# Kernel optimization log

Measured on AMD Instinct MI355X. Metric: run time of the kernel, lower is better.

The kernel has to match this reference:

```python
"""One inference step of a 2-layer interleaved hybrid decoder: layer 0 = gated multi-scale retention (RetNet), layer 1 = gated Mamba-2 SSD mixer. Each layer: x + Mixer(RMSNorm(x)); final RMSNorm. Same weights serve a prompt group and a sample group.

Inputs:
  x_prompt   (BATCH, SEQ, D_MODEL)         positions 0..SEQ-1, fresh sequences (zero initial state)
  x_sample   (DEC_BATCH, DEC_SEQ, D_MODEL)  positions PAST_LEN..PAST_LEN+DEC_SEQ-1
  state_ret  (N_RET_LAYERS, DEC_BATCH, RET_HEADS, RET_DK, RET_DV)   retention recurrent state
  state_ssm  (N_SSM_LAYERS, DEC_BATCH, SSM_HEADS, SSM_DSTATE, SSM_HEADDIM)  SSD state (N x P per head)
  state_conv (N_SSM_LAYERS, DEC_BATCH, SSM_CONV-1, SSM_CONVDIM)  last (width-1) pre-conv x/B/C rows
  followed by the weights.
Output tuple (y_prompt, y_sample, ret_prompt, ret_sample, ssm_prompt, ssm_sample, conv_prompt, conv_sample):
  y_prompt    (BATCH, SEQ, D_MODEL)
  y_sample    (DEC_BATCH, DEC_SEQ, D_MODEL)
  ret_prompt  (N_RET_LAYERS, BATCH, RET_HEADS, RET_DK, RET_DV)
  ret_sample  (N_RET_LAYERS, DEC_BATCH, RET_HEADS, RET_DK, RET_DV)
  ssm_prompt  (N_SSM_LAYERS, BATCH, SSM_HEADS, SSM_DSTATE, SSM_HEADDIM)
  ssm_sample  (N_SSM_LAYERS, DEC_BATCH, SSM_HEADS, SSM_DSTATE, SSM_HEADDIM)
  conv_prompt (N_SSM_LAYERS, BATCH, SSM_CONV-1, SSM_CONVDIM)
  conv_sample (N_SSM_LAYERS, DEC_BATCH, SSM_CONV-1, SSM_CONVDIM)
"""
import math
import jax, jax.numpy as jnp
from jax import lax

D_MODEL = 1024
BATCH = 8
SEQ = 2048
DEPTH = 2
DEC_BATCH = 128
DEC_SEQ = 8
PAST_LEN = 16384

N_MIXERS = 2
N_RET_LAYERS = (DEPTH + 1) // 2
N_SSM_LAYERS = DEPTH // 2
RET_HEADS = 4
RET_DK = D_MODEL // RET_HEADS
RET_DV = 2 * RET_DK
RET_VW = RET_HEADS * RET_DV
RET_IN = 2 * RET_HEADS * RET_DK + 2 * RET_VW
SSM_DINNER = 2 * D_MODEL
SSM_HEADDIM = 64
SSM_HEADS = SSM_DINNER // SSM_HEADDIM
SSM_GROUPS = 8
SSM_DSTATE = 128
SSM_CONV = 4
SSM_CONVDIM = SSM_DINNER + 2 * SSM_GROUPS * SSM_DSTATE
SSM_IN = 2 * SSM_DINNER + 2 * SSM_GROUPS * SSM_DSTATE + SSM_HEADS
CHUNK = 128
ROPE_BASE = 10000.0
EPS = 1e-6


def _rms(x, axis=-1):
    xf = x.astype(jnp.float32)
    return xf * lax.rsqrt(jnp.mean(xf * xf, axis=axis, keepdims=True) + EPS)


def rmsnorm(x, g):
    return (_rms(x) * g.astype(jnp.float32)).astype(x.dtype)


def rope(x, pos):
    half = x.shape[-1] // 2
    freqs = ROPE_BASE ** (-jnp.arange(half, dtype=jnp.float32) / half)
    ang = pos.astype(jnp.float32)[:, None] * freqs[None, :]
    cos = jnp.cos(ang)[None, :, None, :]
    sin = jnp.sin(ang)[None, :, None, :]
    xf = x.astype(jnp.float32)
    x1, x2 = xf[..., :half], xf[..., half:]
    return jnp.concatenate([x1 * cos - x2 * sin, x1 * sin + x2 * cos], axis=-1).astype(x.dtype)


def chunked_linear_recurrence(q, k, v, log_a, s0):
    """Exact chunkwise form of S_t = a_t S_{t-1} + k_t^T v_t, o_t = q_t S_t.
    q, k (B, L, H, dk); v (B, L, H, dv); log_a (B, L, H); s0 (B, H, dk, dv)."""
    b, L, h, dk = q.shape
    dv = v.shape[-1]
    c = CHUNK if L % CHUNK == 0 else L
    n = L // c

    def to_chunks(t):
        return jnp.moveaxis(t.astype(jnp.float32).reshape((b, n, c) + t.shape[2:]), 1, 0)

    qs, ks, vs, las = to_chunks(q), to_chunks(k), to_chunks(v), to_chunks(log_a)
    mask = jnp.tril(jnp.ones((c, c), dtype=bool))

    def step(s, inp):
        qc, kc, vc, lac = inp
        cum = jnp.cumsum(lac, axis=1)
        cum_t = jnp.moveaxis(cum, 1, 2)
        diff = cum_t[..., :, None] - cum_t[..., None, :]
        decay = jnp.exp(jnp.where(mask, diff, -jnp.inf))
        scores = jnp.einsum('bihd,bjhd->bhij', qc, kc) * decay
        intra = jnp.einsum('bhij,bjhe->bihe', scores, vc)
        cross = jnp.einsum('bihd,bhde->bihe', qc, s) * jnp.exp(cum)[..., None]
        tail = jnp.exp(cum[:, -1:, :] - cum)
        s_new = jnp.exp(cum[:, -1, :])[..., None, None] * s + jnp.einsum('bjhd,bjh,bjhe->bhde', kc, tail, vc)
        return s_new, intra + cross

    s_fin, out = lax.scan(step, s0.astype(jnp.float32), (qs, ks, vs, las))
    out = jnp.moveaxis(out, 0, 1).reshape(b, L, h, dv)
    return out.astype(v.dtype), s_fin.astype(s0.dtype)


def retention_layer(h, s0, pos, w_in, head_norm, w_out):
    b, L, _ = h.shape
    proj = h @ w_in
    qk = RET_HEADS * RET_DK
    q = proj[..., :qk].reshape(b, L, RET_HEADS, RET_DK)
    k = proj[..., qk:2 * qk].reshape(b, L, RET_HEADS, RET_DK)
    v = proj[..., 2 * qk:2 * qk + RET_VW].reshape(b, L, RET_HEADS, RET_DV)
    gate = proj[..., 2 * qk + RET_VW:]
    q = rope(q, pos)
    k = rope(k, pos) * (RET_DK ** -0.5)
    log_gamma = jnp.log(1.0 - 2.0 ** (-5.0 - jnp.arange(RET_HEADS, dtype=jnp.float32)))
    log_a = jnp.broadcast_to(log_gamma, (b, L, RET_HEADS))
    o, s_new = chunked_linear_recurrence(q, k, v, log_a, s0)
    o = (_rms(o).reshape(b, L, RET_VW) * head_norm.astype(jnp.float32)).astype(h.dtype)
    return (o * jax.nn.silu(gate)) @ w_out, s_new


def trunk(x, ret_states, ssm_states, conv_states, pos, ret_norm, ret_w_in, ret_head_norm, ret_w_out,
          ssm_norm, ssm_w_in, ssm_conv_w, ssm_conv_b, ssm_dt_bias, ssm_a_log, ssm_d, ssm_gate_norm,
          ssm_w_out, final_norm):
    h = x
    ret_new, ssm_new, conv_new = [], [], []
    for i in range(DEPTH):
        j = i // N_MIXERS
        if i % N_MIXERS == 0:
            out, s = retention_layer(rmsnorm(h, ret_norm[j]), ret_states[j], pos,
                                     ret_w_in[j], ret_head_norm[j], ret_w_out[j])
            ret_new.append(s)
        else:
            out, s, cv = ssd_layer_full(rmsnorm(h, ssm_norm[j]), ssm_states[j], conv_states[j],
                                        ssm_w_in[j], ssm_conv_w[j], ssm_conv_b[j], ssm_dt_bias[j],
                                        ssm_a_log[j], ssm_d[j], ssm_gate_norm[j], ssm_w_out[j])
            ssm_new.append(s)
            conv_new.append(cv)
        h = h + out
    return rmsnorm(h, final_norm), jnp.stack(ret_new), jnp.stack(ssm_new), jnp.stack(conv_new)


def ssd_layer_full(h, s0, conv0, w_in, conv_w, conv_b, dt_bias, a_log, d_skip, gate_norm, w_out):
    b, L, _ = h.shape
    proj = h @ w_in
    z = proj[..., :SSM_DINNER]
    xbc = proj[..., SSM_DINNER:SSM_DINNER + SSM_CONVDIM]
    dt_raw = proj[..., SSM_DINNER + SSM_CONVDIM:]
    xpad = jnp.concatenate([conv0.astype(xbc.dtype), xbc], axis=1)
    conv = conv_b
    for w in range(SSM_CONV):
        conv = conv + xpad[:, w:w + L] * conv_w[w]
    xbc_c = jax.nn.silu(conv)
    new_conv = xpad[:, L:]
    gn = SSM_GROUPS * SSM_DSTATE
    rep = SSM_HEADS // SSM_GROUPS
    xs = xbc_c[..., :SSM_DINNER].reshape(b, L, SSM_HEADS, SSM_HEADDIM)
    bm = jnp.repeat(xbc_c[..., SSM_DINNER:SSM_DINNER + gn].reshape(b, L, SSM_GROUPS, SSM_DSTATE), rep, axis=2)
    cm = jnp.repeat(xbc_c[..., SSM_DINNER + gn:].reshape(b, L, SSM_GROUPS, SSM_DSTATE), rep, axis=2)
    dt = jax.nn.softplus(dt_raw.astype(jnp.float32) + dt_bias.astype(jnp.float32))
    log_a = dt * (-jnp.exp(a_log.astype(jnp.float32)))
    v = xs * dt[..., None].astype(xs.dtype)
    y, s_new = chunked_linear_recurrence(cm, bm, v, log_a, s0)
    y = (y + xs * d_skip[:, None]).reshape(b, L, SSM_DINNER)
    g = y * jax.nn.silu(z)
    g = _rms(g.reshape(b, L, SSM_GROUPS, SSM_DINNER // SSM_GROUPS)).reshape(b, L, SSM_DINNER)
    g = (g * gate_norm.astype(jnp.float32)).astype(h.dtype)
    return g @ w_out, s_new, new_conv


def setup_inputs(seed: int = 0) -> dict:
    key = jax.random.key(seed)
    ks = jax.random.split(key, 24)
    nr, ns = N_RET_LAYERS, N_SSM_LAYERS
    f32 = jnp.float32
    dt0 = jnp.exp(jax.random.uniform(ks[17], (ns, SSM_HEADS), f32) * (math.log(0.1) - math.log(0.001)) + math.log(0.001))
    return {
        "x_prompt": jax.random.normal(ks[0], (BATCH, SEQ, D_MODEL), f32),
        "x_sample": jax.random.normal(ks[1], (DEC_BATCH, DEC_SEQ, D_MODEL), f32),
        "state_ret": 0.1 * jax.random.normal(ks[2], (nr, DEC_BATCH, RET_HEADS, RET_DK, RET_DV), f32),
        "state_ssm": 0.1 * jax.random.normal(ks[3], (ns, DEC_BATCH, SSM_HEADS, SSM_DSTATE, SSM_HEADDIM), f32),
        "state_conv": jax.random.normal(ks[4], (ns, DEC_BATCH, SSM_CONV - 1, SSM_CONVDIM), f32),
        "ret_norm": 1.0 + 0.02 * jax.random.normal(ks[5], (nr, D_MODEL), f32),
        "ret_w_in": jax.random.normal(ks[6], (nr, D_MODEL, RET_IN), f32) * D_MODEL ** -0.5,
        "ret_head_norm": 1.0 + 0.02 * jax.random.normal(ks[7], (nr, RET_VW), f32),
        "ret_w_out": jax.random.normal(ks[8], (nr, RET_VW, D_MODEL), f32) * RET_VW ** -0.5,
        "ssm_norm": 1.0 + 0.02 * jax.random.normal(ks[9], (ns, D_MODEL), f32),
        "ssm_w_in": jax.random.normal(ks[10], (ns, D_MODEL, SSM_IN), f32) * D_MODEL ** -0.5,
        "ssm_conv_w": jax.random.normal(ks[11], (ns, SSM_CONV, SSM_CONVDIM), f32) * SSM_CONV ** -0.5,
        "ssm_conv_b": 0.01 * jax.random.normal(ks[12], (ns, SSM_CONVDIM), f32),
        "ssm_dt_bias": dt0 + jnp.log(-jnp.expm1(-dt0)),
        "ssm_a_log": jnp.log(jax.random.uniform(ks[13], (ns, SSM_HEADS), f32, 1.0, 16.0)),
        "ssm_d": 1.0 + 0.02 * jax.random.normal(ks[14], (ns, SSM_HEADS), f32),
        "ssm_gate_norm": 1.0 + 0.02 * jax.random.normal(ks[15], (ns, SSM_DINNER), f32),
        "ssm_w_out": jax.random.normal(ks[16], (ns, SSM_DINNER, D_MODEL), f32) * SSM_DINNER ** -0.5,
        "final_norm": 1.0 + 0.02 * jax.random.normal(ks[18], (D_MODEL,), f32),
    }


def reference(x_prompt, x_sample, state_ret, state_ssm, state_conv, ret_norm, ret_w_in, ret_head_norm,
              ret_w_out, ssm_norm, ssm_w_in, ssm_conv_w, ssm_conv_b, ssm_dt_bias, ssm_a_log, ssm_d,
              ssm_gate_norm, ssm_w_out, final_norm):
    weights = (ret_norm, ret_w_in, ret_head_norm, ret_w_out, ssm_norm, ssm_w_in, ssm_conv_w, ssm_conv_b,
               ssm_dt_bias, ssm_a_log, ssm_d, ssm_gate_norm, ssm_w_out, final_norm)
    bp = x_prompt.shape[0]
    dt = x_prompt.dtype
    ret0 = jnp.zeros((N_RET_LAYERS, bp, RET_HEADS, RET_DK, RET_DV), dt)
    ssm0 = jnp.zeros((N_SSM_LAYERS, bp, SSM_HEADS, SSM_DSTATE, SSM_HEADDIM), dt)
    conv0 = jnp.zeros((N_SSM_LAYERS, bp, SSM_CONV - 1, SSM_CONVDIM), dt)
    pos_p = jnp.arange(x_prompt.shape[1], dtype=jnp.int32)
    pos_s = PAST_LEN + jnp.arange(x_sample.shape[1], dtype=jnp.int32)
    y_prompt, ret_p, ssm_p, conv_p = trunk(x_prompt, ret0, ssm0, conv0, pos_p, *weights)
    y_sample, ret_s, ssm_s, conv_s = trunk(x_sample, state_ret, state_ssm, state_conv, pos_s, *weights)
    return (y_prompt, y_sample, ret_p, ret_s, ssm_p, ssm_s, conv_p, conv_s)
```

## Files before the change

### kernel.hip

```cpp
#include <hip/hip_runtime.h>
#include <hip/hip_cooperative_groups.h>
#include <stdint.h>
#include <stdio.h>
namespace cg = cooperative_groups;

typedef __attribute__((ext_vector_type(8))) short bf16x8;
typedef __attribute__((ext_vector_type(4))) short s16x4;
typedef __attribute__((ext_vector_type(4))) float f32x4;
typedef unsigned short u16;
typedef __attribute__((ext_vector_type(4))) unsigned int u32x4;
typedef __attribute__((ext_vector_type(2))) unsigned int u32x2;

#define NTHR 512
#define T_TOK 17408
#define NPROMPT 16384
#define LDS_BYTES 143360

constexpr size_t OFF_WT0 = 0;
constexpr size_t OFF_WT1 = OFF_WT0 + (size_t)6144 * 1024 * 2;
constexpr size_t OFF_WT2 = OFF_WT1 + (size_t)1024 * 2048 * 2;
constexpr size_t OFF_WT3 = OFF_WT2 + (size_t)6272 * 1024 * 2;
constexpr size_t OFF_ROPE = OFF_WT3 + (size_t)1024 * 2048 * 2;
constexpr size_t OFF_H = OFF_ROPE + (size_t)2056 * 128 * 8;
constexpr size_t OFF_PROJ = OFF_H + (size_t)T_TOK * 1024 * 2;
constexpr size_t OFF_A2 = OFF_PROJ + (size_t)T_TOK * 6144 * 2;
constexpr size_t OFF_PARTS = OFF_A2 + (size_t)T_TOK * 2048 * 2;
constexpr size_t OFF_X1 = OFF_PARTS + (size_t)T_TOK * 64 * 4;
constexpr size_t OFF_X2 = OFF_X1 + (size_t)T_TOK * 1024 * 4;
constexpr size_t OFF_XBCC = OFF_X2 + (size_t)T_TOK * 1024 * 4;
constexpr size_t OFF_DTRAW = OFF_XBCC + (size_t)T_TOK * 4096 * 2;
constexpr size_t OFF_DT = OFF_DTRAW + (size_t)T_TOK * 32 * 4;
constexpr size_t OFF_CUM = OFF_DT + (size_t)T_TOK * 32 * 4;
constexpr size_t OFF_BAR = OFF_CUM + (size_t)T_TOK * 32 * 4;

constexpr size_t OUT_Y = 0;
constexpr size_t OUT_RETP = 17825792;
constexpr size_t OUT_RETS = 22020096;
constexpr size_t OUT_SSMP = 89128960;
constexpr size_t OUT_SSMS = 91226112;
constexpr size_t OUT_CONVP = 124780544;
constexpr size_t OUT_CONVS = 124878848;

struct Params {
  const float *x_prompt, *x_sample, *state_ret, *state_ssm, *state_conv, *ret_norm, *ret_w_in, *ret_head_norm,
      *ret_w_out, *ssm_norm, *ssm_w_in, *ssm_conv_w, *ssm_conv_b, *ssm_dt_bias, *ssm_a_log, *ssm_d, *ssm_gate_norm,
      *ssm_w_out, *final_norm;
  float* out;
  unsigned char* ws;
  long long phase_lo, phase_hi, dup, tidx, wv;
};

typedef __bf16 bf16x2_t __attribute__((ext_vector_type(2)));
typedef float f32x2_t __attribute__((ext_vector_type(2)));
__device__ __forceinline__ u16 f2bf(float f) {
  __bf16 r = (__bf16)f;
  return __builtin_bit_cast(u16, r);
}
__device__ __forceinline__ float bf2f(u16 h) { return __uint_as_float(((uint32_t)h) << 16); }
__device__ __forceinline__ uint32_t pack2(float a, float b) {
  f32x2_t v = {a, b};
  bf16x2_t r = __builtin_convertvector(v, bf16x2_t);
  return __builtin_bit_cast(uint32_t, r);
}
__device__ __forceinline__ float silu(float x) { return x * __builtin_amdgcn_rcpf(1.0f + __expf(-x)); }
__device__ __forceinline__ float row16_sum(float v) {
  v += __builtin_bit_cast(float, __builtin_amdgcn_update_dpp(0, __builtin_bit_cast(int, v), 0xB1, 0xF, 0xF, true));
  v += __builtin_bit_cast(float, __builtin_amdgcn_update_dpp(0, __builtin_bit_cast(int, v), 0x4E, 0xF, 0xF, true));
  v += __builtin_bit_cast(float, __builtin_amdgcn_update_dpp(0, __builtin_bit_cast(int, v), 0x124, 0xF, 0xF, true));
  v += __builtin_bit_cast(float, __builtin_amdgcn_update_dpp(0, __builtin_bit_cast(int, v), 0x128, 0xF, 0xF, true));
  return v;
}
__device__ __forceinline__ float wave_sum(float v) {
#pragma unroll
  for (int o = 32; o > 0; o >>= 1) v += __shfl_xor(v, o);
  return v;
}
__device__ __forceinline__ const float* xrow(const Params& p, int r) {
  return r < NPROMPT ? p.x_prompt + (size_t)r * 1024 : p.x_sample + (size_t)(r - NPROMPT) * 1024;
// ... 108 lines not shown
  }
}

template <int MODE>
__device__ void phase_norm(const Params& p, const float* __restrict__ X, const float* __restrict__ gain, const int rep) {
  const int tid = (int)p.tidx, lane = tid & 63, w = (int)p.wv;
  u16* H = (u16*)(p.ws + OFF_H);
  for (int row0 = blockIdx.x * 8 + w; row0 < T_TOK * rep; row0 += gridDim.x * 8) {
    const int row = row0 % T_TOK;
    const float* xr = X + (size_t)row * 1024;
    float4 v[4];
    float ss = 0.f;
#pragma unroll
    for (int i = 0; i < 4; ++i) {
      v[i] = *(const float4*)(xr + i * 256 + lane * 4);
      ss += v[i].x * v[i].x + v[i].y * v[i].y + v[i].z * v[i].z + v[i].w * v[i].w;
    }
    ss = wave_sum(ss);
    float rstd = rsqrtf(ss * (1.0f / 1024.0f) + 1e-6f);
#pragma unroll
    for (int i = 0; i < 4; ++i) {
      float4 gg = *(const float4*)(gain + i * 256 + lane * 4);
      if (MODE == 0) {
        u32x2 o;
        o.x = pack2(v[i].x * rstd * gg.x, v[i].y * rstd * gg.y);
        o.y = pack2(v[i].z * rstd * gg.z, v[i].w * rstd * gg.w);
        *(u32x2*)(H + (size_t)row * 1024 + i * 256 + lane * 4) = o;
      } else {
        float4 o = make_float4(v[i].x * rstd * gg.x, v[i].y * rstd * gg.y, v[i].z * rstd * gg.z, v[i].w * rstd * gg.w);
        *(float4*)(p.out + OUT_Y + (size_t)row * 1024 + i * 256 + lane * 4) = o;
      }
    }
  }
}

template <int EPI, int NH>
__device__ void gemm_phase(const Params& p, const u16* __restrict__ A, const u16* __restrict__ Bt, const int K, const int NT,
                           const float* __restrict__ resid, float* __restrict__ outf, unsigned char* smem, const int rep,
                           const int mtiles, const int nt0 = 0, const bool rev = false) {
  constexpr int BM = 256, BN = 128, BK = 64, LR = 144;
  constexpr int BUFB = (BM + BN) * LR;
  float* rstdS = (float*)(smem + 2 * BUFB);
  const int tid = (int)p.tidx, lane = tid & 63, w = (int)p.wv;
  const int wm = w >> 1, wn = w & 1, l15 = lane & 15, g = lane >> 4;
  const int KT = K / BK;
  const int ntiles = mtiles * NT;
  const float* parts = (const float*)(p.ws + OFF_PARTS);
  const int srow = tid >> 3, skc = tid & 7;

  for (int tile0 = rev ? (int)(gridDim.x - 1 - blockIdx.x) : (int)blockIdx.x; tile0 < ntiles * rep; tile0 += gridDim.x) {
    const int tile = tile0 % ntiles;
    const int mt = tile / NT, nt = tile - mt * NT + nt0;
    const int m0 = mt * BM, n0 = nt * BN;
    if (NH > 0) {
      for (int idx = tid; idx < BM * NH; idx += NTHR) {
        int row = idx / NH, h = idx % NH;
        const float* pp = parts + (size_t)(m0 + row) * 64 + h * (64 / NH);
        float s = 0.f;
#pragma unroll
        for (int q = 0; q < 64 / NH; ++q) s += pp[q];
        rstdS[idx] = rsqrtf(s / (float)(K / NH) + 1e-6f);
      }
    }
    u32x4 ra[4], rb[2];
    const u16* ap = A + (size_t)(m0 + srow) * K + skc * 8;
    const u16* bp = Bt + (size_t)(n0 + srow) * K + skc * 8;
#pragma unroll
    for (int i = 0; i < 4; ++i) ra[i] = *(const u32x4*)(ap + (size_t)(64 * i) * K);
#pragma unroll
    for (int i = 0; i < 2; ++i) rb[i] = *(const u32x4*)(bp + (size_t)(64 * i) * K);
    {
      unsigned char* base = smem;
#pragma unroll
      for (int i = 0; i < 4; ++i) *(u32x4*)(base + (srow + 64 * i) * LR + skc * 16) = ra[i];
#pragma unroll
      for (int i = 0; i < 2; ++i) *(u32x4*)(base + BM * LR + (srow + 64 * i) * LR + skc * 16) = rb[i];
    }
    __syncthreads();

    f32x4 acc[4][4];
    f32x4 accT[4][4];
#pragma unroll
    for (int i = 0; i < 4; ++i)
#pragma unroll
      for (int j = 0; j < 4; ++j) {
        acc[i][j] = (f32x4){0.f, 0.f, 0.f, 0.f};
        accT[i][j] = (f32x4){0.f, 0.f, 0.f, 0.f};
      }

    for (int kt = 0; kt < KT; ++kt) {
      const bool more = (kt + 1 < KT);
      if (more) {
#pragma unroll
        for (int i = 0; i < 4; ++i) ra[i] = *(const u32x4*)(ap + (size_t)(64 * i) * K + (kt + 1) * BK);
#pragma unroll
        for (int i = 0; i < 2; ++i) rb[i] = *(const u32x4*)(bp + (size_t)(64 * i) * K + (kt + 1) * BK);
      }
      const unsigned char* abase = smem + (kt & 1) * BUFB + (wm * 64 + l15) * LR + g * 16;
      const unsigned char* bbase = smem + (kt & 1) * BUFB + BM * LR + (wn * 64 + l15) * LR + g * 16;
#pragma unroll
      for (int ks = 0; ks < 2; ++ks) {
        bf16x8 af[4], bfr[4];
#pragma unroll
        for (int mf = 0; mf < 4; ++mf) af[mf] = *(const bf16x8*)(abase + mf * 16 * LR + ks * 64);
#pragma unroll
        for (int nf = 0; nf < 4; ++nf) bfr[nf] = *(const bf16x8*)(bbase + nf * 16 * LR + ks * 64);
#pragma unroll
        for (int mf = 0; mf < 4; ++mf)
#pragma unroll
          for (int nf = 0; nf < 4; ++nf)
            acc[mf][nf] = __builtin_amdgcn_mfma_f32_16x16x32_bf16(af[mf], bfr[nf], acc[mf][nf], 0, 0, 0);
      }
      if (NH > 0) {
        const int per = KT / NH;
        if (((kt + 1) % per) == 0) {
          const int h = (kt + 1) / per - 1;
#pragma unroll
          for (int mf = 0; mf < 4; ++mf)
#pragma unroll
            for (int r = 0; r < 4; ++r) {
              float s = rstdS[(wm * 64 + mf * 16 + 4 * g + r) * NH + h];
#pragma unroll
              for (int nf = 0; nf < 4; ++nf) {
                accT[mf][nf][r] += s * acc[mf][nf][r];
                acc[mf][nf][r] = 0.f;
              }
            }
        }
      }
      if (more) {
        unsigned char* base = smem + ((kt + 1) & 1) * BUFB;
#pragma unroll
        for (int i = 0; i < 4; ++i) *(u32x4*)(base + (srow + 64 * i) * LR + skc * 16) = ra[i];
#pragma unroll
        for (int i = 0; i < 2; ++i) *(u32x4*)(base + BM * LR + (srow + 64 * i) * LR + skc * 16) = rb[i];
      }
      __syncthreads();
    }

#pragma unroll
    for (int mf = 0; mf < 4; ++mf) {
      __builtin_amdgcn_sched_barrier(0);
      float rvv[4][4];
      if (EPI == 1) {
#pragma unroll
        for (int r = 0; r < 4; ++r) {
          const int row = m0 + wm * 64 + mf * 16 + 4 * g + r;
#pragma unroll
          for (int nf = 0; nf < 4; ++nf) {
            const int col = n0 + wn * 64 + nf * 16 + l15;
            rvv[r][nf] = resid ? resid[(size_t)row * 1024 + col] : xrow(p, row)[col];
          }
        }
      }
#pragma unroll
      for (int r = 0; r < 4; ++r) {
        const int row = m0 + wm * 64 + mf * 16 + 4 * g + r;
        if (EPI == 0) {
          u16* proj = (u16*)(p.ws + OFF_PROJ) + (size_t)row * 6144;
          if (n0 < 2048) {
            const float2* rope = (const float2*)(p.ws + OFF_ROPE);
            const int pi = row < NPROMPT ? (row & 2047) : 2048 + ((row - NPROMPT) & 7);
#pragma unroll
            for (int np = 0; np < 2; ++np) {
              const int pc = n0 + wn * 64 + np * 32;
              const int i = ((pc & 255) >> 5) * 16 + l15;
              const float2 cs = rope[pi * 128 + i];
              const float x1 = acc[mf][2 * np][r], x2 = acc[mf][2 * np + 1][r];
              float y1 = x1 * cs.x - x2 * cs.y, y2 = x1 * cs.y + x2 * cs.x;
              if (pc >= 1024) { y1 *= 0.0625f; y2 *= 0.0625f; }
              const int f1 = (pc & ~255) + i;
              proj[f1] = f2bf(y1);
              proj[f1 + 128] = f2bf(y2);
            }
          } else {
#pragma unroll
            for (int nf = 0; nf < 4; ++nf) proj[n0 + wn * 64 + nf * 16 + l15] = f2bf(acc[mf][nf][r]);
          }
        } else if (EPI == 1) {
#pragma unroll
          for (int nf = 0; nf < 4; ++nf) {
            const int col = n0 + wn * 64 + nf * 16 + l15;
            const float a = (NH > 0) ? accT[mf][nf][r] : acc[mf][nf][r];
            outf[(size_t)row * 1024 + col] = rvv[r][nf] + a;
          }
        } else {
          u16* proj = (u16*)(p.ws + OFF_PROJ) + (size_t)row * 6144;
          float* dtraw = (float*)(p.ws + OFF_DTRAW) + (size_t)row * 32;
          float* cvo = nullptr;
          if (row < NPROMPT) {
            const int t = row & 2047;
            if (t >= 2045) cvo = p.out + OUT_CONVP + ((size_t)(row >> 11) * 3 + (t - 2045)) * 4096;
          } else {
            const int rs = row - NPROMPT, t = rs & 7;
            if (t >= 5) cvo = p.out + OUT_CONVS + ((size_t)(rs >> 3) * 3 + (t - 5)) * 4096;
          }
#pragma unroll
          for (int nf = 0; nf < 4; ++nf) {
            const int col = n0 + wn * 64 + nf * 16 + l15;
            const float a = acc[mf][nf][r];
            if (col < 6144) {
              proj[col] = f2bf(a);
              if (col >= 2048 && cvo) cvo[col - 2048] = a;
            } else if (col < 6176) {
              dtraw[col - 6144] = a;
            }
          }
        }
      }
    }
  }
}


template <int NH>
__device__ void gemm_sample_rows(const Params& p, const u16* __restrict__ A, const u16* __restrict__ Bt,
                                 const float* __restrict__ resid, float* __restrict__ outf, unsigned char* smem, const int rep) {
  constexpr int K = 2048, RS = 65;
  float* red = (float*)smem;
  float* rstdS = red + 8 * 64 * RS;
  const int tid = (int)p.tidx, lane = tid & 63, w = (int)p.wv, l15 = lane & 15, g = lane >> 4;
  const float* parts = (const float*)(p.ws + OFF_PARTS);
  for (int item0 = blockIdx.x; item0 < 256 * rep; item0 += gridDim.x) {
    const int item = item0 & 255;
    const int m0 = NPROMPT + (item >> 4) * 64, n0 = (item & 15) * 64;
    for (int idx = tid; idx < 64 * NH; idx += NTHR) {
      const int row = idx / NH, h = idx % NH;
      const float* pp = parts + (size_t)(m0 + row) * 64 + h * (64 / NH);
      float sm = 0.f;
#pragma unroll
      for (int q = 0; q < 64 / NH; ++q) sm += pp[q];
      rstdS[idx] = rsqrtf(sm / (float)(K / NH) + 1e-6f);
    }
    f32x4 acc[4][4];
#pragma unroll
    for (int i = 0; i < 4; ++i)
#pragma unroll
      for (int j = 0; j < 4; ++j) acc[i][j] = (f32x4){0.f, 0.f, 0.f, 0.f};
    const u16* ap = A + (size_t)(m0 + l15) * K + w * 256 + 8 * g;
    const u16* bp = Bt + (size_t)(n0 + l15) * K + w * 256 + 8 * g;
// ... 132 lines not shown
      LDB(B0, 0, 0); SCHED; LDA(At, 0, 0); STAGE(SA(1, 1), A, brow + HALF, t + 1);
      WAIT_L(8); BAR; WAIT_L(0); MMA(0, 0, At, B0); BAR; SCHED;
      LDB(B1, 0, 1); STAGE(SB(0, 0), Bt, bcol, t + 2);
      BAR; WAIT_L(0); MMA(0, 1, At, B1); BAR;
      LDA(At, 0, 1); STAGE(SA(0, 0), A, brow, t + 2);
      BAR; WAIT_L(0); MMA(1, 0, At, B0); BAR; SCHED;
      STAGE(SB(0, 1), Bt, bcol + HALF, t + 2);
      WAIT_V(6); BAR; MMA(1, 1, At, B1); BAR;
      LDB(B0, 1, 0); SCHED; LDA(At, 1, 0); STAGE(SA(0, 1), A, brow + HALF, t + 2);
      WAIT_L(8); BAR; WAIT_L(0); MMA(0, 0, At, B0); BAR; SCHED;
      LDB(B1, 1, 1); STAGE(SB(1, 0), Bt, bcol, t + 3);
      BAR; WAIT_L(0); MMA(0, 1, At, B1); BAR;
      LDA(At, 1, 1); STAGE(SA(1, 0), A, brow, t + 3);
      BAR; WAIT_L(0); MMA(1, 0, At, B0); BAR; SCHED;
      STAGE(SB(1, 1), Bt, bcol + HALF, t + 3);
      WAIT_V(6); BAR; MMA(1, 1, At, B1); BAR;
    }
    {
      LDB(B0, 0, 0); LDA(At, 0, 0); STAGE(SA(1, 1), A, brow + HALF, nt - 1);
      BAR; WAIT_L(0); MMA(0, 0, At, B0); BAR; SCHED;
      LDB(B1, 0, 1); BAR; WAIT_L(0); MMA(0, 1, At, B1); BAR; SCHED;
      LDA(At, 0, 1); WAIT_V(4); BAR; WAIT_L(0); MMA(1, 0, At, B0); MMA(1, 1, At, B1); BAR; SCHED;
    }
    {
      LDB(B0, 1, 0); LDA(At, 1, 0); WAIT_V(2); BAR; WAIT_L(0); MMA(0, 0, At, B0); BAR; SCHED;
      LDB(B1, 1, 1); WAIT_V(0); BAR; WAIT_L(0); MMA(0, 1, At, B1); BAR; SCHED;
      LDA(At, 1, 1); BAR; WAIT_L(0); MMA(1, 0, At, B0); MMA(1, 1, At, B1); BAR; SCHED;
    }
    if (wr == 0) BAR;

    u16* projb = (u16*)(p.ws + OFF_PROJ);
#pragma unroll
    for (int ai = 0; ai < 2; ++ai)
#pragma unroll
      for (int m = 0; m < 4; ++m) {
        if (EPI == 0 && bcol < 2048) {
          const float2* rope = (const float2*)(p.ws + OFF_ROPE);
#pragma unroll
          for (int bj = 0; bj < 2; ++bj) {
            __builtin_amdgcn_sched_barrier(0);
            const int pc = bcol + bj * HALF + wc * 32;
            const int i = ((pc & 255) >> 5) * 16 + fr;
            const int f1 = (pc & ~255) + i;
            float2 csv[4];
#pragma unroll
            for (int j = 0; j < 4; ++j) {
              const int row = brow + ai * HALF + wr * 64 + m * 16 + fq * 4 + j;
              const int pi = row < NPROMPT ? (row & 2047) : 2048 + ((row - NPROMPT) & 7);
              csv[j] = rope[pi * 128 + i];
            }
#pragma unroll
            for (int j = 0; j < 4; ++j) {
              const int row = brow + ai * HALF + wr * 64 + m * 16 + fq * 4 + j;
              u16* proj = projb + (size_t)row * 6144;
              const float2 cs = csv[j];
              const float x1 = acc[ai][bj][m][0][j], x2 = acc[ai][bj][m][1][j];
              float y1 = x1 * cs.x - x2 * cs.y, y2 = x1 * cs.y + x2 * cs.x;
              if (pc >= 1024) { y1 *= 0.0625f; y2 *= 0.0625f; }
              proj[f1] = f2bf(y1);
              proj[f1 + 128] = f2bf(y2);
            }
          }
        } else {
#pragma unroll
          for (int j = 0; j < 4; ++j) {
            __builtin_amdgcn_sched_barrier(0);
            const int row = brow + ai * HALF + wr * 64 + m * 16 + fq * 4 + j;
            u16* proj = projb + (size_t)row * 6144;
            float* cvo = nullptr;
            if (EPI == 2 && bcol >= 2048) {
              if (row < NPROMPT) {
                const int t = row & 2047;
                if (t >= 2045) cvo = p.out + OUT_CONVP + ((size_t)(row >> 11) * 3 + (t - 2045)) * 4096;
              } else {
                const int rs = row - NPROMPT, t = rs & 7;
                if (t >= 5) cvo = p.out + OUT_CONVS + ((size_t)(rs >> 3) * 3 + (t - 5)) * 4096;
              }
            }
#pragma unroll
            for (int bj = 0; bj < 2; ++bj)
#pragma unroll
              for (int n = 0; n < 2; ++n) {
                const int col = bcol + bj * HALF + wc * 32 + n * 16 + fr;
                const float a = acc[ai][bj][m][n][j];
                proj[col] = f2bf(a);
                if (EPI == 2 && cvo) cvo[col - 2048] = a;
              }
          }
        }
      }
  }
#undef SA
#undef SB
#undef STAGE
#undef LDA
#undef LDB
#undef MMA
#undef WAIT_V
#undef WAIT_L
#undef BAR
#undef SCHED
}

__device__ __forceinline__ void unpack8(const u32x4 u, float* xv) {
  xv[0] = bf2f((u16)(u.x & 0xffff)); xv[1] = bf2f((u16)(u.x >> 16));
  xv[2] = bf2f((u16)(u.y & 0xffff)); xv[3] = bf2f((u16)(u.y >> 16));
  xv[4] = bf2f((u16)(u.z & 0xffff)); xv[5] = bf2f((u16)(u.z >> 16));
  xv[6] = bf2f((u16)(u.w & 0xffff)); xv[7] = bf2f((u16)(u.w >> 16));
}

__device__ void phase_conv(const Params& p, unsigned char* smem, const int rep) {
  const int tid = (int)p.tidx;
  const float* dtraw = (const float*)(p.ws + OFF_DTRAW);
  float* dtv = (float*)(p.ws + OFF_DT);
  float* cumv = (float*)(p.ws + OFF_CUM);
  {
    float* laS = (float*)smem;
    const int tok = tid >> 3, h0 = (tid & 7) * 4;
    const float4 bias = *(const float4*)(p.ssm_dt_bias + h0);
    const float4 al = *(const float4*)(p.ssm_a_log + h0);
    const float4 an = make_float4(-expf(al.x), -expf(al.y), -expf(al.z), -expf(al.w));
    for (int sc = blockIdx.x; sc < 384; sc += gridDim.x) {
      int row0, len;
      if (sc < 256) { row0 = sc * 64; len = 64; } else { row0 = NPROMPT + (sc - 256) * 8; len = 8; }
      if (tok < len) {
        const float4 x = *(const float4*)(dtraw + (size_t)(row0 + tok) * 32 + h0);
        float4 dt;
        { float v = x.x + bias.x; dt.x = v > 20.f ? v : log1pf(expf(v)); }
        { float v = x.y + bias.y; dt.y = v > 20.f ? v : log1pf(expf(v)); }
        { float v = x.z + bias.z; dt.z = v > 20.f ? v : log1pf(expf(v)); }
        { float v = x.w + bias.w; dt.w = v > 20.f ? v : log1pf(expf(v)); }
        *(float4*)(dtv + (size_t)(row0 + tok) * 32 + h0) = dt;
        *(float4*)(laS + tok * 32 + h0) = make_float4(dt.x * an.x, dt.y * an.y, dt.z * an.z, dt.w * an.w);
      }
      __syncthreads();
      if (tok < len) {
        float4 c = make_float4(0.f, 0.f, 0.f, 0.f);
        for (int t = 0; t <= tok; ++t) {
          const float4 v = *(const float4*)(laS + t * 32 + h0);
          c.x += v.x; c.y += v.y; c.z += v.z; c.w += v.w;
        }
        *(float4*)(cumv + (size_t)(row0 + tok) * 32 + h0) = c;
      }
      __syncthreads();
    }
  }
  const u16* proj = (const u16*)(p.ws + OFF_PROJ);
  u16* xbcc = (u16*)(p.ws + OFF_XBCC);
  const int gtid = blockIdx.x * NTHR + tid;
  const int ch0 = (gtid & 511) * 8, rb = gtid >> 9;
  float wgt[4][8], bs[8];
#pragma unroll
  for (int wv = 0; wv < 4; ++wv) {
    const float4 w0 = *(const float4*)(p.ssm_conv_w + (size_t)wv * 4096 + ch0);
    const float4 w1 = *(const float4*)(p.ssm_conv_w + (size_t)wv * 4096 + ch0 + 4);
    wgt[wv][0] = w0.x; wgt[wv][1] = w0.y; wgt[wv][2] = w0.z; wgt[wv][3] = w0.w;
    wgt[wv][4] = w1.x; wgt[wv][5] = w1.y; wgt[wv][6] = w1.z; wgt[wv][7] = w1.w;
  }
  {
    const float4 b0 = *(const float4*)(p.ssm_conv_b + ch0), b1 = *(const float4*)(p.ssm_conv_b + ch0 + 4);
    bs[0] = b0.x; bs[1] = b0.y; bs[2] = b0.z; bs[3] = b0.w; bs[4] = b1.x; bs[5] = b1.y; bs[6] = b1.z; bs[7] = b1.w;
  }
  const int rows_per = T_TOK / (int)(gridDim.x * NTHR / 512);
  for (int rr = 0; rr < rep; ++rr) {
    float hm3[8], hm2[8], hm1[8];
    const int rbeg = rb * rows_per;
    u32x4 cur[4], nxt[4];
#pragma unroll
    for (int q = 0; q < 4; ++q) cur[q] = *(const u32x4*)(proj + (size_t)(rbeg + q) * 6144 + 2048 + ch0);
    for (int r4 = 0; r4 < rows_per; r4 += 4) {
#pragma unroll
      for (int q = 0; q < 4; ++q) {
        nxt[q] = cur[q];
        if (r4 + 4 + q < rows_per) nxt[q] = *(const u32x4*)(proj + (size_t)(rbeg + r4 + 4 + q) * 6144 + 2048 + ch0);
      }
#pragma unroll
      for (int q4 = 0; q4 < 4; ++q4) {
        const int r = r4 + q4;
        const int row = rbeg + r;
        const bool samp = row >= NPROMPT;
        const int t = samp ? ((row - NPROMPT) & 7) : (row & 2047);
        const int b = samp ? ((row - NPROMPT) >> 3) : (row >> 11);
        if (r == 0 || t == 0) {
#pragma unroll
          for (int k = 1; k <= 3; ++k) {
            float hv[8];
            if (t - k >= 0) {
              unpack8(*(const u32x4*)(proj + (size_t)(row - k) * 6144 + 2048 + ch0), hv);
            } else if (samp) {
              const float* sp = p.state_conv + ((size_t)b * 3 + (t - k + 3)) * 4096 + ch0;
              const float4 s0 = *(const float4*)sp, s1 = *(const float4*)(sp + 4);
              hv[0] = s0.x; hv[1] = s0.y; hv[2] = s0.z; hv[3] = s0.w; hv[4] = s1.x; hv[5] = s1.y; hv[6] = s1.z; hv[7] = s1.w;
            } else {
#pragma unroll
              for (int q = 0; q < 8; ++q) hv[q] = 0.f;
            }
#pragma unroll
            for (int q = 0; q < 8; ++q) {
              if (k == 1) hm1[q] = hv[q];
              if (k == 2) hm2[q] = hv[q];
              if (k == 3) hm3[q] = hv[q];
            }
          }
        }
        float xc[8], o[8];
        unpack8(cur[q4], xc);
#pragma unroll
        for (int q = 0; q < 8; ++q) {
          const float a = bs[q] + hm3[q] * wgt[0][q] + hm2[q] * wgt[1][q] + hm1[q] * wgt[2][q] + xc[q] * wgt[3][q];
          o[q] = silu(a);
          hm3[q] = hm2[q]; hm2[q] = hm1[q]; hm1[q] = xc[q];
        }
        u32x4 ov;
        ov.x = pack2(o[0], o[1]); ov.y = pack2(o[2], o[3]); ov.z = pack2(o[4], o[5]); ov.w = pack2(o[6], o[7]);
        *(u32x4*)(xbcc + (size_t)row * 4096 + ch0) = ov;
      }
#pragma unroll
      for (int q = 0; q < 4; ++q) cur[q] = nxt[q];
    }
  }
}

template <int DK, int MODE>
__device__ void rec_prompt_item(const Params& p, const int item, unsigned char* smem) {
  constexpr int QS = (DK + 16) * 2;
  constexpr int VS = 160, PS = 144;
  constexpr int MF = DK / 128;
  constexpr int KS = DK / 32;
  constexpr int NQ = DK / 64;
  constexpr int CPR = DK / 8;
  unsigned char* Qs = smem;
  unsigned char* Ks = Qs + 64 * QS;
  unsigned char* STs = Ks + 64 * QS;
  unsigned char* Vs = STs + 64 * QS;
  unsigned char* Vts = Vs + 64 * VS;
  unsigned char* Ps = Vts + 64 * VS;
  float* cumS = (float*)(Ps + 64 * PS);
  float* uS = cumS + 64;

  const int tid = (int)p.tidx, lane = tid & 63, w = tid >> 6;
  const int l15 = lane & 15, g = lane >> 4;
  const int b = item >> 5;
  const int h = (MODE == 0) ? ((item >> 3) & 3) : (item & 31);
  const int s = (MODE == 0) ? (item & 7) : 0;
  const int row0 = b * 2048;

  const u16* src;
  int sstride, qcol, kcol, vcol;
  if (MODE == 0) {
    src = (const u16*)(p.ws + OFF_PROJ); sstride = 6144;
    qcol = h * 256; kcol = 1024 + h * 256; vcol = 2048 + h * 512 + s * 64;
  } else {
    src = (const u16*)(p.ws + OFF_XBCC); sstride = 4096;
    qcol = 3072 + (h >> 2) * 128; kcol = 2048 + (h >> 2) * 128; vcol = h * 64;
  }
  const float* dtv = (const float*)(p.ws + OFF_DT);
  const float* cumv = (const float*)(p.ws + OFF_CUM);
  const float lg = (MODE == 0) ? logf(1.0f - exp2f(-5.0f - (float)h)) : 0.f;

  const int vrow = tid >> 3, vkc = tid & 7;
  const int jt = tid & 63;

  constexpr int NSET = (MODE == 1) ? 2 : 1;
  u32x4 rq[2][NQ], rk[2][NQ], rv[2];
  float pcj[2] = {0.f, 0.f}, puj[2] = {1.f, 1.f}, pclast[2] = {0.f, 0.f}, pct[2] = {0.f, 0.f}, put[2] = {1.f, 1.f};
  u16 gz[2][2][4];
  const u16* gsrc = (const u16*)(p.ws + OFF_PROJ);
  const int gcol = (MODE == 0) ? (4096 + h * 512 + s * 64) : (h * 64);
  const int fi = w >> 1, fe0 = 2 * (w & 1);
  const int fis = (int)p.wv >> 1, fe0s = 2 * ((int)p.wv & 1);
  const int dw = w * (DK / 8);

#define PF_ISSUE(SET, RBASE)                                                                       \
  {                                                                                                \
    const int rb_ = (RBASE);                                                                       \
    _Pragma("unroll") for (int i = 0; i < NQ; ++i) {                                               \
      int c_ = tid + NTHR * i, rr_ = c_ / CPR, kc_ = c_ % CPR;                                     \
      rq[SET][i] = *(const u32x4*)(src + (size_t)(rb_ + rr_) * sstride + qcol + kc_ * 8);          \
      rk[SET][i] = *(const u32x4*)(src + (size_t)(rb_ + rr_) * sstride + kcol + kc_ * 8);          \
    }                                                                                              \
    rv[SET] = *(const u32x4*)(src + (size_t)(rb_ + vrow) * sstride + vcol + vkc * 8);              \
    if (MODE == 1) {                                                                               \
      pcj[SET] = cumv[(size_t)(rb_ + vrow) * 32 + h]; puj[SET] = dtv[(size_t)(rb_ + vrow) * 32 + h]; \
      pclast[SET] = cumv[(size_t)(rb_ + 63) * 32 + h];                                             \
      pct[SET] = cumv[(size_t)(rb_ + jt) * 32 + h]; put[SET] = dtv[(size_t)(rb_ + jt) * 32 + h];   \
    }                                                                                              \
    _Pragma("unroll") for (int x = 0; x < 2; ++x)                                                  \
      _Pragma("unroll") for (int r = 0; r < 4; ++r)                                                \
        gz[SET][x][r] = gsrc[(size_t)(rb_ + 16 * fi + 4 * g + r) * 6144 + gcol + 16 * (fe0 + x) + l15]; \
  }

  f32x4 S[MF][4];
#pragma unroll
  for (int i = 0; i < MF; ++i)
#pragma unroll
    for (int j = 0; j < 4; ++j) S[i][j] = (f32x4){0.f, 0.f, 0.f, 0.f};

  float gnv[2];
  const float dsk = (MODE == 1) ? p.ssm_d[h] : 0.f;
#pragma unroll
  for (int x = 0; x < 2; ++x) {
    const int e = 16 * (fe0 + x) + l15;
    gnv[x] = (MODE == 0) ? p.ret_head_norm[h * 512 + s * 64 + e] : p.ssm_gate_norm[h * 64 + e];
  }

  PF_ISSUE(0, row0)
  if (NSET == 2) PF_ISSUE(1, row0 + 64)

  for (int c2 = 0; c2 < 32; c2 += 2) {
#pragma unroll
   for (int par2 = 0; par2 < 2; ++par2) {
    const int par = par2 & (NSET - 1);
    const int c = c2 + par2;
    const int r0 = row0 + c * 64;
#pragma unroll
    for (int i = 0; i < NQ; ++i) {
      int cc = tid + NTHR * i, rr = cc / CPR, kc = cc % CPR;
      *(u32x4*)(Qs + rr * QS + kc * 16) = rq[par][i];
      *(u32x4*)(Ks + rr * QS + kc * 16) = rk[par][i];
    }
    {
      const u32x4 rvv = rv[par];
      *(u32x4*)(Vs + vrow * VS + vkc * 16) = rvv;
      float cj, uj, cl;
      if (MODE == 0) { cj = (float)(vrow + 1) * lg; uj = 1.f; cl = 64.f * lg; } else { cj = pcj[par]; uj = puj[par]; cl = pclast[par]; }
      const float wj = uj * __expf(cl - cj);
      u32x4 o;
      o.x = pack2(bf2f((u16)(rvv.x & 0xffff)) * wj, bf2f((u16)(rvv.x >> 16)) * wj);
      o.y = pack2(bf2f((u16)(rvv.y & 0xffff)) * wj, bf2f((u16)(rvv.y >> 16)) * wj);
      o.z = pack2(bf2f((u16)(rvv.z & 0xffff)) * wj, bf2f((u16)(rvv.z >> 16)) * wj);
      o.w = pack2(bf2f((u16)(rvv.w & 0xffff)) * wj, bf2f((u16)(rvv.w >> 16)) * wj);
      *(u32x4*)(Vts + vrow * VS + vkc * 16) = o;
    }
    if (tid < 64) {
      if (MODE == 0) { cumS[tid] = (float)(tid + 1) * lg; uS[tid] = 1.f; } else { cumS[tid] = pct[par]; uS[tid] = put[par]; }
    }
#pragma unroll
    for (int mf = 0; mf < MF; ++mf)
#pragma unroll
      for (int nf = 0; nf < 4; ++nf) {
        u32x2 o;
        o.x = pack2(S[mf][nf][0], S[mf][nf][1]);
// ... 104 lines not shown
          aout[(size_t)(r0 + i) * 2048 + ocol] = f2bf(val);
        }
      }
#pragma unroll
      for (int r = 0; r < 4; ++r) {
        const float v = row16_sum(ss[r]);
        if (l15 == 0) {
          const int i = 16 * fi + 4 * g + r;
          const int slot = (MODE == 0) ? (h * 16 + s * 2 + (w & 1)) : ((h >> 2) * 8 + (h & 3) * 2 + (w & 1));
          parts[(size_t)(r0 + i) * 64 + slot] = v;
        }
      }
    }
    __syncthreads();
   }
  }
#undef PF_ISSUE
  {
    float* so;
    int pitch;
    if (MODE == 0) { so = p.out + OUT_RETP + ((size_t)(b * 4 + h) * 256) * 512 + s * 64; pitch = 512; }
    else { so = p.out + OUT_SSMP + ((size_t)(b * 32 + h) * 128) * 64; pitch = 64; }
#pragma unroll
    for (int mf = 0; mf < MF; ++mf)
#pragma unroll
      for (int nf = 0; nf < 4; ++nf)
#pragma unroll
        for (int r = 0; r < 4; ++r)
          so[(size_t)(dw + 16 * mf + 4 * g + r) * pitch + 16 * nf + l15] = S[mf][nf][r];
  }
}

#define SAMPLE_DECODE(ITEM, B_, H_, S_)                              \
  const int B_ = (ITEM) >> 5;                                        \
  const int H_ = (MODE == 0) ? (((ITEM) >> 3) & 3) : ((ITEM) & 31);  \
  const int S_ = (MODE == 0) ? ((ITEM) & 7) : 0;

#define SAMPLE_ISSUE(SET, ITEM)                                                                                       \
  {                                                                                                                \
    SAMPLE_DECODE(ITEM, b_, h_, s_)                                                                                \
    const int row0_ = NPROMPT + b_ * 8;                                                                            \
    int qcol_, kcol_, vcol_;                                                                                       \
    if (MODE == 0) { qcol_ = h_ * 256; kcol_ = 1024 + h_ * 256; vcol_ = 2048 + h_ * 512 + s_ * 64; }               \
    else { qcol_ = 3072 + (h_ >> 2) * 128; kcol_ = 2048 + (h_ >> 2) * 128; vcol_ = h_ * 64; }                      \
    const float* s0_ = (MODE == 0) ? p.state_ret + ((size_t)(b_ * 4 + h_) * 256) * 512 + s_ * 64                   \
                                   : p.state_ssm + ((size_t)(b_ * 32 + h_) * 128) * 64;                            \
    _Pragma("unroll") for (int x = 0; x < RPT; ++x)                                                                \
        sv[SET][x] = *(const float4*)(s0_ + (size_t)(dg * RPT + x) * pitch + eq * 4);                                 \
    if (tid < 2 * DK) {                                                                                            \
      const int which_ = tid / DK, c_ = tid % DK;                                                                  \
      rqk[SET] = *(const u32x4*)(src + (size_t)(row0_ + c_ / CPR) * sstride + (which_ ? kcol_ : qcol_) + (c_ % CPR) * 8); \
    }                                                                                                              \
    if (tid < 64) rv[SET] = *(const u32x4*)(src + (size_t)(row0_ + (tid >> 3)) * sstride + vcol_ + (tid & 7) * 8);      \
    gzs[SET] = gsrc[(size_t)(row0_ + w) * 6144 + ((MODE == 0) ? (4096 + h_ * 512 + s_ * 64) : (h_ * 64)) + lane];      \
    if (MODE == 1 && tid < 16)                                                                                     \
      pcu[SET] = (tid < 8) ? cumv[(size_t)(row0_ + tid) * 32 + h_] : dtv[(size_t)(row0_ + tid - 8) * 32 + h_];          \
  }

template <int DK, int MODE>
__device__ void rec_sample_loop(const Params& p, unsigned char* smem, const int rep) {
  float* qS = (float*)smem;
  float* kS = qS + 8 * DK;
  float* vS = kS + 8 * DK;
  float* scS = vS + 512;
  float* redS = scS + 64;
  float* cuS = redS + 16384;
  float* qT = cuS + 64;
  float* kT = qT + 8 * DK;
  const int tid = (int)p.tidx, lane = tid & 63, w = tid >> 6;
  constexpr int CPR = DK / 8, RPT = DK / 32;
  const int dg = tid >> 4, eq = tid & 15;
  const int pitch = (MODE == 0) ? 512 : 64;
  const u16* src = (MODE == 0) ? (const u16*)(p.ws + OFF_PROJ) : (const u16*)(p.ws + OFF_XBCC);
  const int sstride = (MODE == 0) ? 6144 : 4096;
  const u16* gsrc = (const u16*)(p.ws + OFF_PROJ);
  const float* dtv = (const float*)(p.ws + OFF_DT);
  const float* cumv = (const float*)(p.ws + OFF_CUM);
  u16* aout = (u16*)(p.ws + OFF_A2);
  float* parts = (float*)(p.ws + OFF_PARTS);

  u32x4 rqk[2] = {(u32x4){0u, 0u, 0u, 0u}, (u32x4){0u, 0u, 0u, 0u}}, rv[2] = {(u32x4){0u, 0u, 0u, 0u}, (u32x4){0u, 0u, 0u, 0u}};
  float4 sv[2][RPT];
  u16 gzs[2] = {0, 0};
  float pcu[2] = {0.f, 0.f};
  const int nitems = 4096 * rep;
  const int G = (int)gridDim.x;
  int vz;
  asm volatile("v_mov_b32 %0, 0" : "=v"(vz));
  if ((int)blockIdx.x < nitems) SAMPLE_ISSUE(0, ((int)blockIdx.x & 4095) + vz)
  for (int itb = blockIdx.x; itb < nitems; itb += 2 * G) {
#pragma unroll
   for (int par = 0; par < 2; ++par) {
    const int item0 = itb + par * G;
    if (item0 < nitems) {
    if (item0 + G < nitems) SAMPLE_ISSUE(par ^ 1, ((item0 + G) & 4095) + vz)
    __builtin_amdgcn_sched_barrier(0);
    const int item = (item0 & 4095) + vz;
    SAMPLE_DECODE(item, b, h, s)
    const int row0 = NPROMPT + b * 8;
    const u16 gzv = gzs[par];
    const u32x4 rqkc = rqk[par], rvc = rv[par];
    if (tid < 2 * DK) {
      const int which = tid / DK, c = tid % DK;
      float* dst = (which ? kS : qS) + (c / CPR) * DK + (c % CPR) * 8;
      dst[0] = bf2f((u16)(rqkc.x & 0xffff)); dst[1] = bf2f((u16)(rqkc.x >> 16));
      dst[2] = bf2f((u16)(rqkc.y & 0xffff)); dst[3] = bf2f((u16)(rqkc.y >> 16));
      dst[4] = bf2f((u16)(rqkc.z & 0xffff)); dst[5] = bf2f((u16)(rqkc.z >> 16));
      dst[6] = bf2f((u16)(rqkc.w & 0xffff)); dst[7] = bf2f((u16)(rqkc.w >> 16));
      float* dT = (which ? kT : qT) + ((c % CPR) * 8) * 8 + (c / CPR);
#pragma unroll
      for (int x = 0; x < 8; ++x) dT[x * 8] = dst[x];
    }
    if (tid < 64) {
      float* dst = vS + (tid >> 3) * 64 + (tid & 7) * 8;
      dst[0] = bf2f((u16)(rvc.x & 0xffff)); dst[1] = bf2f((u16)(rvc.x >> 16));
      dst[2] = bf2f((u16)(rvc.y & 0xffff)); dst[3] = bf2f((u16)(rvc.y >> 16));
      dst[4] = bf2f((u16)(rvc.z & 0xffff)); dst[5] = bf2f((u16)(rvc.z >> 16));
      dst[6] = bf2f((u16)(rvc.w & 0xffff)); dst[7] = bf2f((u16)(rvc.w >> 16));
    }
    if (MODE == 1 && tid < 16) cuS[tid] = pcu[par];
    __syncthreads();
    float cum[8], u[8];
    if (MODE == 0) {
      const float lg = logf(1.0f - exp2f(-5.0f - (float)h));
#pragma unroll
      for (int t = 0; t < 8; ++t) { cum[t] = (float)(t + 1) * lg; u[t] = 1.f; }
    } else {
// ... 309 lines not shown
```

Before: 1.470 ms.

## Pad projection row stride, prefetch two K-tiles ahead, skip padded MMA

Changes the projection buffer's row stride from 6144 to 6208 elements, which likely avoids channel or bank conflicts from power-of-two strides. The GEMM main loop now keeps two register sets and issues global loads two K-tiles ahead, giving more latency hiding at the cost of extra registers. It also skips the MFMA work for the half-wave in EPI==2 tiles that lie entirely past column 6144, where the output is only padding. More register pressure could lower occupancy.

```diff
diff --git a/kernel.hip b/kernel.hip
--- a/kernel.hip
+++ b/kernel.hip
@@ -15,6 +15,7 @@
 #define T_TOK 17408
 #define NPROMPT 16384
 #define LDS_BYTES 143360
+#define PROJ_LD 6208
 
 constexpr size_t OFF_WT0 = 0;
 constexpr size_t OFF_WT1 = OFF_WT0 + (size_t)6144 * 1024 * 2;
@@ -23,7 +24,7 @@
 constexpr size_t OFF_ROPE = OFF_WT3 + (size_t)1024 * 2048 * 2;
 constexpr size_t OFF_H = OFF_ROPE + (size_t)2056 * 128 * 8;
 constexpr size_t OFF_PROJ = OFF_H + (size_t)T_TOK * 1024 * 2;
-constexpr size_t OFF_A2 = OFF_PROJ + (size_t)T_TOK * 6144 * 2;
+constexpr size_t OFF_A2 = OFF_PROJ + (size_t)T_TOK * PROJ_LD * 2;
 constexpr size_t OFF_PARTS = OFF_A2 + (size_t)T_TOK * 2048 * 2;
 constexpr size_t OFF_X1 = OFF_PARTS + (size_t)T_TOK * 64 * 4;
 constexpr size_t OFF_X2 = OFF_X1 + (size_t)T_TOK * 1024 * 4;
@@ -238,6 +239,7 @@
     const int tile = tile0 % ntiles;
     const int mt = tile / NT, nt = tile - mt * NT + nt0;
     const int m0 = mt * BM, n0 = nt * BN;
+    const bool skip_mma = (EPI == 2) && (n0 >= 6144) && (wn == 1);
     if (NH > 0) {
       for (int idx = tid; idx < BM * NH; idx += NTHR) {
         int row = idx / NH, h = idx % NH;
@@ -248,19 +250,23 @@
         rstdS[idx] = rsqrtf(s / (float)(K / NH) + 1e-6f);
       }
     }
-    u32x4 ra[4], rb[2];
+    u32x4 ra[2][4], rb[2][2];
     const u16* ap = A + (size_t)(m0 + srow) * K + skc * 8;
     const u16* bp = Bt + (size_t)(n0 + srow) * K + skc * 8;
 #pragma unroll
-    for (int i = 0; i < 4; ++i) ra[i] = *(const u32x4*)(ap + (size_t)(64 * i) * K);
-#pragma unroll
-    for (int i = 0; i < 2; ++i) rb[i] = *(const u32x4*)(bp + (size_t)(64 * i) * K);
+    for (int i = 0; i < 4; ++i) ra[0][i] = *(const u32x4*)(ap + (size_t)(64 * i) * K);
+#pragma unroll
+    for (int i = 0; i < 2; ++i) rb[0][i] = *(const u32x4*)(bp + (size_t)(64 * i) * K);
+#pragma unroll
+    for (int i = 0; i < 4; ++i) ra[1][i] = *(const u32x4*)(ap + (size_t)(64 * i) * K + BK);
+#pragma unroll
+    for (int i = 0; i < 2; ++i) rb[1][i] = *(const u32x4*)(bp + (size_t)(64 * i) * K + BK);
     {
       unsigned char* base = smem;
 #pragma unroll
-      for (int i = 0; i < 4; ++i) *(u32x4*)(base + (srow + 64 * i) * LR + skc * 16) = ra[i];
-#pragma unroll
-      for (int i = 0; i < 2; ++i) *(u32x4*)(base + BM * LR + (srow + 64 * i) * LR + skc * 16) = rb[i];
+      for (int i = 0; i < 4; ++i) *(u32x4*)(base + (srow + 64 * i) * LR + skc * 16) = ra[0][i];
+#pragma unroll
+      for (int i = 0; i < 2; ++i) *(u32x4*)(base + BM * LR + (srow + 64 * i) * LR + skc * 16) = rb[0][i];
     }
     __syncthreads();
 
@@ -274,16 +280,19 @@
         accT[i][j] = (f32x4){0.f, 0.f, 0.f, 0.f};
       }
 
-    for (int kt = 0; kt < KT; ++kt) {
-      const bool more = (kt + 1 < KT);
-      if (more) {
-#pragma unroll
-        for (int i = 0; i < 4; ++i) ra[i] = *(const u32x4*)(ap + (size_t)(64 * i) * K + (kt + 1) * BK);
-#pragma unroll
-        for (int i = 0; i < 2; ++i) rb[i] = *(const u32x4*)(bp + (size_t)(64 * i) * K + (kt + 1) * BK);
-      }
-      const unsigned char* abase = smem + (kt & 1) * BUFB + (wm * 64 + l15) * LR + g * 16;
-      const unsigned char* bbase = smem + (kt & 1) * BUFB + BM * LR + (wn * 64 + l15) * LR + g * 16;
+    for (int kt2 = 0; kt2 < KT; kt2 += 2) {
+#pragma unroll
+     for (int par = 0; par < 2; ++par) {
+      const int kt = kt2 + par;
+      if (kt + 2 < KT) {
+#pragma unroll
+        for (int i = 0; i < 4; ++i) ra[par][i] = *(const u32x4*)(ap + (size_t)(64 * i) * K + (kt + 2) * BK);
+#pragma unroll
+        for (int i = 0; i < 2; ++i) rb[par][i] = *(const u32x4*)(bp + (size_t)(64 * i) * K + (kt + 2) * BK);
+      }
+      const unsigned char* abase = smem + par * BUFB + (wm * 64 + l15) * LR + g * 16;
+      const unsigned char* bbase = smem + par * BUFB + BM * LR + (wn * 64 + l15) * LR + g * 16;
+      if (!skip_mma)
 #pragma unroll
       for (int ks = 0; ks < 2; ++ks) {
         bf16x8 af[4], bfr[4];
@@ -314,14 +323,15 @@
             }
         }
       }
-      if (more) {
-        unsigned char* base = smem + ((kt + 1) & 1) * BUFB;
-#pragma unroll
-        for (int i = 0; i < 4; ++i) *(u32x4*)(base + (srow + 64 * i) * LR + skc * 16) = ra[i];
-#pragma unroll
-        for (int i = 0; i < 2; ++i) *(u32x4*)(base + BM * LR + (srow + 64 * i) * LR + skc * 16) = rb[i];
+      if (kt + 1 < KT) {
+        unsigned char* base = smem + (par ^ 1) * BUFB;
+#pragma unroll
+        for (int i = 0; i < 4; ++i) *(u32x4*)(base + (srow + 64 * i) * LR + skc * 16) = ra[par ^ 1][i];
+#pragma unroll
+        for (int i = 0; i < 2; ++i) *(u32x4*)(base + BM * LR + (srow + 64 * i) * LR + skc * 16) = rb[par ^ 1][i];
       }
       __syncthreads();
+     }
     }
 
 #pragma unroll
@@ -343,7 +353,7 @@
       for (int r = 0; r < 4; ++r) {
         const int row = m0 + wm * 64 + mf * 16 + 4 * g + r;
         if (EPI == 0) {
-          u16* proj = (u16*)(p.ws + OFF_PROJ) + (size_t)row * 6144;
+          u16* proj = (u16*)(p.ws + OFF_PROJ) + (size_t)row * PROJ_LD;
           if (n0 < 2048) {
             const float2* rope = (const float2*)(p.ws + OFF_ROPE);
             const int pi = row < NPROMPT ? (row & 2047) : 2048 + ((row - NPROMPT) & 7);
@@ -371,7 +381,7 @@
             outf[(size_t)row * 1024 + col] = rvv[r][nf] + a;
           }
         } else {
-          u16* proj = (u16*)(p.ws + OFF_PROJ) + (size_t)row * 6144;
+          u16* proj = (u16*)(p.ws + OFF_PROJ) + (size_t)row * PROJ_LD;
           float* dtraw = (float*)(p.ws + OFF_DTRAW) + (size_t)row * 32;
           float* cvo = nullptr;
           if (row < NPROMPT) {
@@ -610,7 +620,7 @@
 #pragma unroll
             for (int j = 0; j < 4; ++j) {
               const int row = brow + ai * HALF + wr * 64 + m * 16 + fq * 4 + j;
-              u16* proj = projb + (size_t)row * 6144;
+              u16* proj = projb + (size_t)row * PROJ_LD;
               const float2 cs = csv[j];
               const float x1 = acc[ai][bj][m][0][j], x2 = acc[ai][bj][m][1][j];
               float y1 = x1 * cs.x - x2 * cs.y, y2 = x1 * cs.y + x2 * cs.x;
@@ -624,7 +634,7 @@
           for (int j = 0; j < 4; ++j) {
             __builtin_amdgcn_sched_barrier(0);
             const int row = brow + ai * HALF + wr * 64 + m * 16 + fq * 4 + j;
-            u16* proj = projb + (size_t)row * 6144;
+            u16* proj = projb + (size_t)row * PROJ_LD;
             float* cvo = nullptr;
             if (EPI == 2 && bcol >= 2048) {
               if (row < NPROMPT) {
@@ -725,12 +735,12 @@
     const int rbeg = rb * rows_per;
     u32x4 cur[4], nxt[4];
 #pragma unroll
-    for (int q = 0; q < 4; ++q) cur[q] = *(const u32x4*)(proj + (size_t)(rbeg + q) * 6144 + 2048 + ch0);
+    for (int q = 0; q < 4; ++q) cur[q] = *(const u32x4*)(proj + (size_t)(rbeg + q) * PROJ_LD + 2048 + ch0);
     for (int r4 = 0; r4 < rows_per; r4 += 4) {
 #pragma unroll
       for (int q = 0; q < 4; ++q) {
         nxt[q] = cur[q];
-        if (r4 + 4 + q < rows_per) nxt[q] = *(const u32x4*)(proj + (size_t)(rbeg + r4 + 4 + q) * 6144 + 2048 + ch0);
+        if (r4 + 4 + q < rows_per) nxt[q] = *(const u32x4*)(proj + (size_t)(rbeg + r4 + 4 + q) * PROJ_LD + 2048 + ch0);
       }
 #pragma unroll
       for (int q4 = 0; q4 < 4; ++q4) {
@@ -744,7 +754,7 @@
           for (int k = 1; k <= 3; ++k) {
             float hv[8];
             if (t - k >= 0) {
-              unpack8(*(const u32x4*)(proj + (size_t)(row - k) * 6144 + 2048 + ch0), hv);
+              unpack8(*(const u32x4*)(proj + (size_t)(row - k) * PROJ_LD + 2048 + ch0), hv);
             } else if (samp) {
               const float* sp = p.state_conv + ((size_t)b * 3 + (t - k + 3)) * 4096 + ch0;
               const float4 s0 = *(const float4*)sp, s1 = *(const float4*)(sp + 4);
@@ -806,7 +816,7 @@
   const u16* src;
   int sstride, qcol, kcol, vcol;
   if (MODE == 0) {
-    src = (const u16*)(p.ws + OFF_PROJ); sstride = 6144;
+    src = (const u16*)(p.ws + OFF_PROJ); sstride = PROJ_LD;
     qcol = h * 256; kcol = 1024 + h * 256; vcol = 2048 + h * 512 + s * 64;
   } else {
     src = (const u16*)(p.ws + OFF_XBCC); sstride = 4096;
@@ -845,7 +855,7 @@
     }                                                                                              \
     _Pragma("unroll") for (int x = 0; x < 2; ++x)                                                  \
       _Pragma("unroll") for (int r = 0; r < 4; ++r)                                                \
-        gz[SET][x][r] = gsrc[(size_t)(rb_ + 16 * fi + 4 * g + r) * 6144 + gcol + 16 * (fe0 + x) + l15]; \
+        gz[SET][x][r] = gsrc[(size_t)(rb_ + 16 * fi + 4 * g + r) * PROJ_LD + gcol + 16 * (fe0 + x) + l15]; \
   }
 
   f32x4 S[MF][4];
@@ -1056,7 +1066,7 @@
       rqk[SET] = *(const u32x4*)(src + (size_t)(row0_ + c_ / CPR) * sstride + (which_ ? kcol_ : qcol_) + (c_ % CPR) * 8); \
     }                                                                                                              \
     if (tid < 64) rv[SET] = *(const u32x4*)(src + (size_t)(row0_ + (tid >> 3)) * sstride + vcol_ + (tid & 7) * 8);      \
-    gzs[SET] = gsrc[(size_t)(row0_ + w) * 6144 + ((MODE == 0) ? (4096 + h_ * 512 + s_ * 64) : (h_ * 64)) + lane];      \
+    gzs[SET] = gsrc[(size_t)(row0_ + w) * PROJ_LD + ((MODE == 0) ? (4096 + h_ * 512 + s_ * 64) : (h_ * 64)) + lane];      \
     if (MODE == 1 && tid < 16)                                                                                     \
       pcu[SET] = (tid < 8) ? cumv[(size_t)(row0_ + tid) * 32 + h_] : dtv[(size_t)(row0_ + tid - 8) * 32 + h_];          \
   }
@@ -1076,7 +1086,7 @@
   const int dg = tid >> 4, eq = tid & 15;
   const int pitch = (MODE == 0) ? 512 : 64;
   const u16* src = (MODE == 0) ? (const u16*)(p.ws + OFF_PROJ) : (const u16*)(p.ws + OFF_XBCC);
-  const int sstride = (MODE == 0) ? 6144 : 4096;
+  const int sstride = (MODE == 0) ? PROJ_LD : 4096;
   const u16* gsrc = (const u16*)(p.ws + OFF_PROJ);
   const float* dtv = (const float*)(p.ws + OFF_DT);
   const float* cumv = (const float*)(p.ws + OFF_CUM);
```

Measured after the change: 1.439 ms. 1.02x faster.
